# Performance work log

Hardware: AMD Instinct MI355X
Metric: run time of the kernel (lower is better)

The kernel has to match this reference:

```python
"""Hybrid decoder trunk: DEPTH layers, each with sandwich-normalised parallel token mixers followed by a sandwich-normalised SwiGLU FFN.

Three token mixers read the same RMS-normalised input through one combined input projection:
  A) multi-head latent attention (low-rank q / kv latents, decoupled shared rotary key),
  B) short gated depthwise convolution y = B * conv3(C * x_in),
  C) forgetting attention (softmax logits plus cumulative log forget-gate bias).
Each branch is projected to D_MODEL, the branches are merged with per-channel sigmoid gates
computed from the input, then one output projection. 16 learned meta tokens are prepended
before layer 0 and removed at the end.

Inputs : x (BATCH, SEQ, D_MODEL) float32 plus per-layer parameters (leading DEPTH axis).
Output : (BATCH, SEQ, D_MODEL).
"""
import jax, jax.numpy as jnp
from jax import lax
import numpy as np

D_MODEL = 2048
BATCH = 4
SEQ = 2048
DEPTH = 4

N_META = 16
BLOCK = 128
EPS = 1e-6
NEG_INF = -1e30
ROPE_THETA = 10000.0
MLA_HEADS = 8
MLA_Q_RANK = 512
MLA_KV_RANK = 512
MLA_NOPE = 128
MLA_ROPE = 64
MLA_V = 128
CONV_WIDTH = 1024
CONV_K = 3
FOX_HEADS = 8
FOX_HEAD_DIM = 128
FORGET_BIAS_MEAN = 2.0
N_BRANCH = 3
BRANCH_WIDTH = 1024
D_FF = -(-8 * D_MODEL // (3 * 256)) * 256
FOX_WIDTH = FOX_HEADS * FOX_HEAD_DIM
IN_SPLITS = (MLA_Q_RANK, MLA_KV_RANK, MLA_ROPE,
             CONV_WIDTH, CONV_WIDTH, CONV_WIDTH,
             FOX_WIDTH, FOX_WIDTH, FOX_WIDTH, FOX_HEADS,
             N_BRANCH * D_MODEL)
D_IN = sum(IN_SPLITS)


def _split_points():
    return [int(v) for v in np.cumsum(IN_SPLITS)[:-1]]


def rms_norm(x, g):
    xf = x.astype(jnp.float32)
    y = xf * lax.rsqrt(jnp.mean(xf * xf, axis=-1, keepdims=True) + EPS) * g.astype(jnp.float32)
    return y.astype(x.dtype)


def rope_tables(length):
    inv_freq = 1.0 / (ROPE_THETA ** (jnp.arange(0, MLA_ROPE, 2, dtype=jnp.float32) / MLA_ROPE))
    ang = jnp.arange(length, dtype=jnp.float32)[:, None] * inv_freq[None, :]
    return jnp.cos(ang)[:, None, :], jnp.sin(ang)[:, None, :]


def apply_rope(x, cos, sin):
    xf = x.astype(jnp.float32)
    x1, x2 = xf[..., : MLA_ROPE // 2], xf[..., MLA_ROPE // 2:]
    return jnp.concatenate([x1 * cos - x2 * sin, x1 * sin + x2 * cos], axis=-1).astype(x.dtype)


def to_heads(t, n_heads):
    b, l, _ = t.shape
    return t.reshape(b, l, n_heads, -1).transpose(0, 2, 1, 3)


def blocked_causal_attention(q, k, v, scale, decay=None):
    """Causal softmax attention swept over 128-query blocks.
    q, k: (B, H, L, dk); v: (B, H, L, dv); decay: optional (B, H, L) float32 cumulative
    log forget gates c, adding c[t] - c[s] to logit[t, s].
    The sequence is front-padded so real tokens start on a block boundary and the
    meta tokens form a leading partial block; padded keys are masked."""
    b, h, l, _ = q.shape
    pad = (-l) % BLOCK
    padw = ((0, 0), (0, 0), (pad, 0), (0, 0))
    qp, kp, vp = jnp.pad(q, padw), jnp.pad(k, padw), jnp.pad(v, padw)
    lp = l + pad
    nb = lp // BLOCK
    kpos = jnp.arange(lp)
    key_ok = kpos >= pad
    q_blocks = qp.reshape(b, h, nb, BLOCK, -1).transpose(2, 0, 1, 3, 4)
    dp = None if decay is None else jnp.pad(decay, ((0, 0), (0, 0), (pad, 0)))

    def attend(qi, i, di):
        s = jnp.einsum('bhqd,bhkd->bhqk', qi, kp, preferred_element_type=jnp.float32) * scale
        if di is not None:
            s = s + (di[..., :, None] - dp[:, :, None, :])
        qpos = i * BLOCK + jnp.arange(BLOCK)
        mask = (kpos[None, :] <= qpos[:, None]) & key_ok[None, :]
        p = jax.nn.softmax(jnp.where(mask, s, NEG_INF), axis=-1).astype(vp.dtype)
        return jnp.einsum('bhqk,bhkd->bhqd', p, vp)

    idx = jnp.arange(nb)
    if decay is None:
        out = lax.map(lambda a: attend(a[0], a[1], None), (q_blocks, idx))
    else:
        d_blocks = dp.reshape(b, h, nb, BLOCK).transpose(2, 0, 1, 3)
        out = lax.map(lambda a: attend(a[0], a[1], a[2]), (q_blocks, idx, d_blocks))
    out = out.transpose(1, 2, 0, 3, 4).reshape(b, h, lp, -1)
    return out[:, :, pad:]


def hybrid_mixer(h, w_in, b_forget, g_q_lat, g_kv_lat, w_uq, w_ukv, conv_w, w_branch, w_out, cos, sin):
    b, l, _ = h.shape
    proj = h @ w_in
    (c_q, c_kv, k_pe, conv_b, conv_c, conv_x,
     f_q, f_k, f_v, f_logit, gate_logit) = jnp.split(proj, _split_points(), axis=-1)

    q = (rms_norm(c_q, g_q_lat) @ w_uq).reshape(b, l, MLA_HEADS, MLA_NOPE + MLA_ROPE)
    q_nope, q_pe = q[..., :MLA_NOPE], apply_rope(q[..., MLA_NOPE:], cos, sin)
    kv = (rms_norm(c_kv, g_kv_lat) @ w_ukv).reshape(b, l, MLA_HEADS, MLA_NOPE + MLA_V)
    k_nope, v_a = kv[..., :MLA_NOPE], kv[..., MLA_NOPE:]
    k_pe = apply_rope(k_pe[:, :, None, :], cos, sin)
    q_a = jnp.concatenate([q_nope, q_pe], axis=-1)
    k_a = jnp.concatenate([k_nope, jnp.broadcast_to(k_pe, (b, l, MLA_HEADS, MLA_ROPE))], axis=-1)
    o_a = blocked_causal_attention(q_a.transpose(0, 2, 1, 3), k_a.transpose(0, 2, 1, 3),
                                   v_a.transpose(0, 2, 1, 3), (MLA_NOPE + MLA_ROPE) ** -0.5)
    o_a = o_a.transpose(0, 2, 1, 3).reshape(b, l, MLA_HEADS * MLA_V)

    u = conv_c * conv_x
    u = lax.conv_general_dilated(u, conv_w[:, None, :].astype(u.dtype), window_strides=(1,),
                                 padding=[(CONV_K - 1, 0)], dimension_numbers=('NWC', 'WIO', 'NWC'),
                                 feature_group_count=CONV_WIDTH)
    o_b = conv_b * u

    log_f = jax.nn.log_sigmoid(f_logit.astype(jnp.float32) + b_forget.astype(jnp.float32))
    c = jnp.cumsum(log_f, axis=1).transpose(0, 2, 1)
    o_c = blocked_causal_attention(to_heads(f_q, FOX_HEADS), to_heads(f_k, FOX_HEADS),
                                   to_heads(f_v, FOX_HEADS), FOX_HEAD_DIM ** -0.5, decay=c)
    o_c = o_c.transpose(0, 2, 1, 3).reshape(b, l, FOX_WIDTH)

    o = jnp.stack([o_a, o_b, o_c], axis=2)
    y = jnp.einsum('blnw,nwd->blnd', o, w_branch)
    gates = jax.nn.sigmoid(gate_logit.astype(jnp.float32)).astype(h.dtype).reshape(b, l, N_BRANCH, D_MODEL)
    merged = jnp.sum(gates * y, axis=2)
    return merged @ w_out


def swiglu(h, w_ffn_in, w_ffn_out):
    g, u = jnp.split(h @ w_ffn_in, 2, axis=-1)
    return (jax.nn.silu(g) * u) @ w_ffn_out


def setup_inputs(seed: int = 0) -> dict:
    key = jax.random.key(seed)
    ks = jax.random.split(key, 18)
    f32 = jnp.float32

    def dense(k, shape, fan_in):
        return jax.random.normal(k, shape, f32) * fan_in ** -0.5

    def gain(k, shape):
        return 1.0 + 0.05 * jax.random.normal(k, shape, f32)

    return {
        "x": jax.random.normal(ks[0], (BATCH, SEQ, D_MODEL), f32),
        "meta": jax.random.normal(ks[1], (N_META, D_MODEL), f32),
        "w_in": dense(ks[2], (DEPTH, D_MODEL, D_IN), D_MODEL),
        "b_forget": FORGET_BIAS_MEAN + 0.1 * jax.random.normal(ks[3], (DEPTH, FOX_HEADS), f32),
        "g_q_lat": gain(ks[4], (DEPTH, MLA_Q_RANK)),
        "g_kv_lat": gain(ks[5], (DEPTH, MLA_KV_RANK)),
        "w_uq": dense(ks[6], (DEPTH, MLA_Q_RANK, MLA_HEADS * (MLA_NOPE + MLA_ROPE)), MLA_Q_RANK),
        "w_ukv": dense(ks[7], (DEPTH, MLA_KV_RANK, MLA_HEADS * (MLA_NOPE + MLA_V)), MLA_KV_RANK),
        "conv_w": dense(ks[8], (DEPTH, CONV_K, CONV_WIDTH), CONV_K),
        "w_branch": dense(ks[9], (DEPTH, N_BRANCH, BRANCH_WIDTH, D_MODEL), BRANCH_WIDTH),
        "w_out": dense(ks[10], (DEPTH, D_MODEL, D_MODEL), D_MODEL),
        "w_ffn_in": dense(ks[11], (DEPTH, D_MODEL, 2 * D_FF), D_MODEL),
        "w_ffn_out": dense(ks[12], (DEPTH, D_FF, D_MODEL), D_FF),
        "g_mix_pre": gain(ks[13], (DEPTH, D_MODEL)),
        "g_mix_post": gain(ks[14], (DEPTH, D_MODEL)),
        "g_ffn_pre": gain(ks[15], (DEPTH, D_MODEL)),
        "g_ffn_post": gain(ks[16], (DEPTH, D_MODEL)),
    }


def reference(x, meta, w_in, b_forget, g_q_lat, g_kv_lat, w_uq, w_ukv, conv_w, w_branch, w_out,
              w_ffn_in, w_ffn_out, g_mix_pre, g_mix_post, g_ffn_pre, g_ffn_post):
    b, s, _ = x.shape
    length = N_META + s
    h = jnp.concatenate([jnp.broadcast_to(meta[None].astype(x.dtype), (b, N_META, D_MODEL)), x], axis=1)
    cos, sin = rope_tables(length)
    for layer in range(DEPTH):
        hn = rms_norm(h, g_mix_pre[layer])
        mix = hybrid_mixer(hn, w_in[layer], b_forget[layer], g_q_lat[layer], g_kv_lat[layer],
                           w_uq[layer], w_ukv[layer], conv_w[layer], w_branch[layer], w_out[layer], cos, sin)
        h = h + rms_norm(mix, g_mix_post[layer])
        hn = rms_norm(h, g_ffn_pre[layer])
        h = h + rms_norm(swiglu(hn, w_ffn_in[layer], w_ffn_out[layer]), g_ffn_post[layer])
    return h[:, N_META:]
```

## Files before the change

kernel.hip:

```cpp
#include <hip/hip_runtime.h>
#include <cstdio>
#include <cstdint>

#ifndef MK_ONE_LAUNCH
#define MK_ONE_LAUNCH 1
#endif
#ifndef FAST_GEMM
#define FAST_GEMM 1
#endif
#ifndef FAST_ATTN
#define FAST_ATTN 1
#endif

#define GAS __attribute__((address_space(1)))
#define LAS __attribute__((address_space(3)))
typedef unsigned short bf16_t;
typedef short bf16x8 __attribute__((ext_vector_type(8)));
typedef float f32x4 __attribute__((ext_vector_type(4)));
typedef float f32x2 __attribute__((ext_vector_type(2)));
typedef unsigned u32x4 __attribute__((ext_vector_type(4)));
typedef unsigned u32x2 __attribute__((ext_vector_type(2)));
typedef __bf16 bf16x2_t __attribute__((ext_vector_type(2)));

constexpr int DM = 2048, NBATCH = 4, SEQ = 2048, DEPTH = 4, NMETA = 16, LSEQ = SEQ + NMETA;
constexpr int MREAL = NBATCH * SEQ;
constexpr int MTOK = MREAL + NBATCH * NMETA;
constexpr int MP = 8448, NPM = MP / 256;
constexpr int DIN = 13384, N1 = 13568, N1T = N1 / 256;
constexpr int DFF = 5632, NH = 8, HQK = 192;
constexpr float EPS = 1e-6f;
constexpr int PC_CQ = 0, PC_CKV = 512, PC_MISC = 1024, PC_CONVB = 1280, PC_CONVC = 2304, PC_CONVX = 3328, PC_FQ = 4352, PC_FK = 5376, PC_FV = 6400, PC_GATE = 7424;
constexpr int CBLD = 2112;

constexpr size_t al256(size_t x) { return (x + 255) & ~(size_t)255; }
constexpr size_t WS_CTL = 0, CTL_ZERO_BYTES = 1u << 20;
constexpr size_t SZ_W1 = (size_t)N1 * DM * 2, SZ_WUQ = (size_t)1536 * 512 * 2, SZ_WUKV = (size_t)2048 * 512 * 2, SZ_WBR = (size_t)DM * 3072 * 2,
                 SZ_WOUT = (size_t)DM * DM * 2, SZ_WF1 = (size_t)2 * DFF * DM * 2, SZ_WF2 = (size_t)DM * DFF * 2;
constexpr size_t WO_W1 = 0, WO_WUQ = WO_W1 + SZ_W1, WO_WUKV = WO_WUQ + SZ_WUQ, WO_WBR = WO_WUKV + SZ_WUKV, WO_WOUT = WO_WBR + SZ_WBR,
                 WO_WF1 = WO_WOUT + SZ_WOUT, WO_WF2 = WO_WF1 + SZ_WF1, W_LAYER = WO_WF2 + SZ_WF2;
constexpr size_t WS_W = CTL_ZERO_BYTES;
constexpr size_t WS_H = al256(WS_W + DEPTH * W_LAYER);
constexpr size_t WS_HN = al256(WS_H + (size_t)MP * DM * 4);
// ... 20 lines not shown
__device__ __forceinline__ unsigned cvtpk(float lo, float hi) { f32x2 v = {lo, hi}; bf16x2_t b = __builtin_convertvector(v, bf16x2_t); return __builtin_bit_cast(unsigned, b); }
__device__ __forceinline__ float bf2f(unsigned short u) { return __uint_as_float((unsigned)u << 16); }
__device__ __forceinline__ float bflo(unsigned w) { return __uint_as_float(w << 16); }
__device__ __forceinline__ float bfhi(unsigned w) { return __uint_as_float(w & 0xffff0000u); }
__device__ __forceinline__ float wave_sum(float v) {
#pragma unroll
    for (int o = 1; o < 64; o <<= 1) v += __shfl_xor(v, o);
    return v;
}
__device__ __forceinline__ float wave_max(float v) {
#pragma unroll
    for (int o = 1; o < 64; o <<= 1) v = fmaxf(v, __shfl_xor(v, o));
    return v;
}
__device__ __forceinline__ float sigmoidf_(float x) { return __builtin_amdgcn_rcpf(1.0f + __builtin_amdgcn_exp2f(-1.4426950408889634f * x)); }
__device__ __forceinline__ int row_of(int b, int t) { return t < NMETA ? MREAL + b * NMETA + t : b * SEQ + t - NMETA; }
__device__ __forceinline__ int t_of(int r) { return r < MREAL ? NMETA + (r & (SEQ - 1)) : (r < MTOK ? ((r - MREAL) & (NMETA - 1)) : 0); }
#define LDS_WAIT() asm volatile("s_waitcnt lgkmcnt(0)" ::: "memory")
#define VM_WAIT() asm volatile("s_waitcnt vmcnt(0)" ::: "memory")

#define XB_TMO      128
#define XB_XCNT(j)  (256  + 64 * (j))
#define XB_XSUB(j)  (1280 + 64 * (j))
#define XB_XGEN(j)  (2304 + 64 * (j))
#define XB_TOP      3328
#define XB_TOPGEN   3392
#define XCD_BAR_WORDS 3456
#define XB_SPIN_CAP (1u << 18)
__device__ __forceinline__ unsigned xb_ld(unsigned* p)              { return __hip_atomic_load(p, __ATOMIC_RELAXED, __HIP_MEMORY_SCOPE_AGENT); }
__device__ __forceinline__ unsigned xb_add(unsigned* p, unsigned v) { return __hip_atomic_fetch_add(p, v, __ATOMIC_RELAXED, __HIP_MEMORY_SCOPE_AGENT); }
__device__ __forceinline__ unsigned xb_xcc_id() { return (unsigned)__builtin_amdgcn_s_getreg((3 << 11) | 20) & 0xFu; }
#define XB_SPIN(cond, bar) do { unsigned _sp = 0; while (cond) { __builtin_amdgcn_s_sleep(1); \
// ... 70 lines not shown
        else { L -= NPM * 8; tile_decode(L, NPM, 6, u.pm, u.pn); u.tag = 1; u.A = Aq + (size_t)u.pm * 256 * 1024; u.B = Bq + (size_t)u.pn * 256 * 1024; }
        return true;
    }
};
struct SchedG3 {
    const char* A; const char* B; int G, c;
    __device__ __forceinline__ bool next(int i, Unit& u) const {
        const int br = i % 3, L = (i / 3) * G + c; if (L >= NPM * 8) return false;
        tile_decode(L, NPM, 8, u.pm, u.pn); u.tag = br;
        u.A = A + ((size_t)u.pm * 256 * 3072 + br * 1024) * 2; u.B = B + ((size_t)u.pn * 256 * 3072 + br * 1024) * 2; return true;
    }
};

__device__ __forceinline__ void st_bf4(bf16_t* p, f32x4 v) { u32x2 w; w.x = cvtpk(v[0], v[1]); w.y = cvtpk(v[2], v[3]); *(u32x2*)p = w; }
struct EpiG1 {
    bf16_t* proj; float* misc;
    __device__ __forceinline__ void operator()(int, int row, int pn, int cj, f32x4 lo, f32x4 hi) const {
        if (pn >= PC_GATE / 256) {
#pragma unroll
            for (int e = 0; e < 4; ++e) { lo[e] = sigmoidf_(lo[e]); hi[e] = sigmoidf_(hi[e]); }
        }
        bf16_t* p = proj + (size_t)row * N1 + pn * 256 + cj;
        st_bf4(p, lo); st_bf4(p + 128, hi);
        if (pn == PC_MISC / 256) *(f32x4*)(misc + (size_t)row * 128 + cj) = lo;
    }
};
struct EpiG2 {
    bf16_t* qa; bf16_t* ka; bf16_t* va; const float* rope;
    __device__ __forceinline__ void qcols(int row, int col, f32x4 v) const {
        const int h = col / HQK, j = col - h * HQK;
        if (j >= 128) {
            const int i0 = (j - 128) >> 1; const float* rp = rope + ((size_t)t_of(row) * 32 + i0) * 2;
            const f32x4 cs = *(const f32x4*)rp;
            v = (f32x4){v[0] * cs[0] - v[1] * cs[1], v[0] * cs[1] + v[1] * cs[0], v[2] * cs[2] - v[3] * cs[3], v[2] * cs[3] + v[3] * cs[2]};
        }
        st_bf4(qa + (size_t)row * 1536 + col, v);
    }
    __device__ __forceinline__ void operator()(int tag, int row, int pn, int cj, f32x4 lo, f32x4 hi) const {
        if (tag == 0) { st_bf4(ka + (size_t)row * 1536 + pn * HQK + cj, lo); st_bf4(va + (size_t)row * 1024 + pn * 128 + cj, hi); }
        else { qcols(row, pn * 256 + cj, lo); qcols(row, pn * 256 + 128 + cj, hi); }
    }
};
struct EpiG3 {
    const bf16_t* proj; float* part; bf16_t* merged;
    __device__ __forceinline__ void one(int tag, int row, int col, f32x4 v) const {
        const u32x2 g = *(const u32x2*)(proj + (size_t)row * N1 + PC_GATE + tag * DM + col);
        v = (f32x4){v[0] * bflo(g.x), v[1] * bfhi(g.x), v[2] * bflo(g.y), v[3] * bfhi(g.y)};
        float* pp = part + (size_t)row * DM + col;
        if (tag > 0) v += *(const f32x4*)pp;
        if (tag < 2) *(f32x4*)pp = v; else st_bf4(merged + (size_t)row * DM + col, v);
    }
    __device__ __forceinline__ void operator()(int tag, int row, int pn, int cj, f32x4 lo, f32x4 hi) const { one(tag, row, pn * 256 + cj, lo); one(tag, row, pn * 256 + 128 + cj, hi); }
};
struct EpiF32 {
    float* out;
    __device__ __forceinline__ void operator()(int, int row, int pn, int cj, f32x4 lo, f32x4 hi) const {
        float* p = out + (size_t)row * DM + pn * 256 + cj; *(f32x4*)p = lo; *(f32x4*)(p + 128) = hi;
    }
};
struct EpiG5 {
    bf16_t* act;
    __device__ __forceinline__ void operator()(int, int row, int pn, int cj, f32x4 lo, f32x4 hi) const {
        f32x4 v;
#pragma unroll
        for (int e = 0; e < 4; ++e) v[e] = lo[e] * sigmoidf_(lo[e]) * hi[e];
        st_bf4(act + (size_t)row * DFF + pn * 128 + cj, v);
    }
};

template <class EF, class Sched>
__device__ __forceinline__ void gemm_simple(int K, int lda, int ldb, const Sched& S, const EF& E) {
    const int tid = threadIdx.x, wid = tid >> 6, lane = tid & 63, wr = wid >> 2, q = wid & 3, fr = lane & 15, fq = lane >> 4;
    Unit u;
#pragma unroll 1
    for (int i = 0; S.next(i, u); ++i) {
        const bf16_t* Ab = (const bf16_t*)u.A; const bf16_t* Bb = (const bf16_t*)u.B;
#pragma unroll 1
        for (int rb = 0; rb < 8; ++rb) {
            const int rloc = wr * 128 + rb * 16 + fr;
            f32x4 acc[4] = {};
            const bf16_t* ap = Ab + (size_t)rloc * lda + fq * 8;
            const bf16_t* bp[4];
#pragma unroll
            for (int n = 0; n < 4; ++n) bp[n] = Bb + (size_t)((n >> 1) * 128 + q * 32 + (n & 1) * 16 + fr) * ldb + fq * 8;
#pragma unroll 2
            for (int k = 0; k < K; k += 32) {
                const bf16x8 a = *(const bf16x8*)(ap + k);
#pragma unroll
                for (int n = 0; n < 4; ++n) { const bf16x8 b = *(const bf16x8*)(bp[n] + k); acc[n] = __builtin_amdgcn_mfma_f32_16x16x32_bf16(b, a, acc[n], 0, 0, 0); }
            }
            const int row = u.pm * 256 + rloc;
#pragma unroll
            for (int n = 0; n < 2; ++n) E(u.tag, row, u.pn, q * 32 + n * 16 + 4 * fq, acc[n], acc[2 + n]);
        }
    }
// ... 61 lines not shown
            PG8_LDB(B0, 1, 0); PG8_LDB(B1, 1, 1); PG8_SCHED; PG8_LDA(At, 1, 0); PG8_STAGE(PG8_SA(0, 1), a2 + hstepA, voffA);
            PG8_WAIT_V(8); PG8_WAIT_L(0); PG8_BAR; PG8_MMA(0, 0, At, B0); PG8_MMA(0, 1, At, B1); PG8_BAR; PG8_SCHED;
            PG8_LDA(At, 1, 1); PG8_STAGE(PG8_SB(1, 0), b3, voffB); PG8_STAGE(PG8_SB(1, 1), b3 + hstepB, voffB); PG8_STAGE(PG8_SA(1, 0), a3, voffA);
            PG8_WAIT_V(8); PG8_WAIT_L(0); PG8_BAR; PG8_MMA(1, 0, At, B0); PG8_MMA(1, 1, At, B1); PG8_BAR; PG8_SCHED;
        }
        if constexpr (ALIGN_EPI) { if (wr == 0) PG8_BAR; }
        {
#pragma unroll
            for (int ai = 0; ai < 2; ++ai)
#pragma unroll
                for (int m = 0; m < 4; ++m) { const int row = cur.pm * 256 + ai * HALF + wr * 64 + m * 16 + fr;
#pragma unroll
                    for (int n = 0; n < 2; ++n) E(cur.tag, row, cur.pn, wc * 32 + n * 16 + 4 * fq, acc[ai][0][m][n], acc[ai][1][m][n]); }
        }
        if (!has_next) break;
#pragma unroll
        for (int a = 0; a < 2; ++a)
#pragma unroll
            for (int b = 0; b < 2; ++b)
#pragma unroll
                for (int m = 0; m < 4; ++m)
#pragma unroll
                    for (int n = 0; n < 2; ++n) acc[a][b][m][n] = (f32x4){0.f, 0.f, 0.f, 0.f};
        cur = nxt; cA = nA; cB = nB; ++ui;
        if constexpr (ALIGN_EPI) { if (wr == 1) PG8_BAR; }
    }
    PG8_WAIT_V(0);
    if constexpr (!ALIGN_EPI) { if (wr == 0) PG8_BAR; }
    PG8_BAR;
#undef PG8_SA
#undef PG8_SB
#undef PG8_STAGE
#undef PG8_LDA
#undef PG8_LDB
#undef PG8_MMA
#undef PG8_WAIT_V
#undef PG8_WAIT_L
#undef PG8_BAR
#undef PG8_SCHED
}
}

template <class EF, class Sched>
__device__ __forceinline__ void run_gemm(LAS unsigned char* lds, int K, int lda, int ldb, const Sched& S, const EF& E) {
#if FAST_GEMM
    pg8::gemm_phase<EF, Sched, true>(lds, K, lda, ldb, S, E);
#else
    gemm_simple<EF, Sched>(K, lda, ldb, S, E);
#endif
}

__device__ __forceinline__ int perm_col(int kind, int n) {
    if (kind == 0) {
        if (n < 1024) return n;
        if (n < 1280) { const int j = n - 1024; return j < 64 ? 1024 + j : (j < 72 ? 7232 + (j - 64) : -1); }
        if (n < PC_FQ) return 1088 + (n - 1280);
        if (n < PC_GATE) return 4160 + (n - PC_FQ);
        return 7240 + (n - PC_GATE);
    }
    if (kind == 1) {
        const int h = n / HQK, j = n - h * HQK; if (j < 128) return n; const int p = j - 128; return h * HQK + 128 + (p >> 1) + 32 * (p & 1);
    }
    if (kind == 2) {
        const int tl = n >> 8, j = n & 255; return j < 128 ? tl * 128 + j : DFF + tl * 128 + (j - 128);
// ... 48 lines not shown
__device__ __forceinline__ void p0_rope(float* rope, int gtid, int ngt) {
    for (int idx = gtid; idx < LSEQ * 32; idx += ngt) {
        const int t = idx >> 5, i = idx & 31;
        double pwd = 1.0; for (int e = 0; e < i; ++e) pwd *= 1.3335214321633240;
        const float pw = (float)pwd;
        const float inv = 1.0f / pw;
        const float ang = (float)t * inv;
        float c, s; sincos_d((double)ang, c, s);
        rope[idx * 2] = c; rope[idx * 2 + 1] = s;
    }
}

__device__ __forceinline__ void t_norm(int mode, bool last, const Ins& in, float* H, const float* MIX, bf16_t* HN, float* out, const float* gpost, const float* gpre, int gw, int NGW, int lane) {
    asm volatile("" : "+v"(lane));
#pragma unroll 1
    for (int r = gw; r < MP; r += NGW) {
        f32x4 v[8];
        if (mode == 0) {
            const float* src = r < MREAL ? in.x + (size_t)r * DM : (r < MTOK ? in.meta + (size_t)((r - MREAL) & 15) * DM : nullptr);
#pragma unroll
            for (int j = 0; j < 8; ++j) v[j] = src ? *(const f32x4*)(src + 256 * j + 4 * lane) : (f32x4){0.f, 0.f, 0.f, 0.f};
        } else {
            f32x4 m[8]; float ss = 0.f;
#pragma unroll
            for (int j = 0; j < 8; ++j) { m[j] = *(const f32x4*)(MIX + (size_t)r * DM + 256 * j + 4 * lane); ss += (m[j][0] * m[j][0] + m[j][1] * m[j][1]) + (m[j][2] * m[j][2] + m[j][3] * m[j][3]); }
            const float rstd = 1.0f / sqrtf(wave_sum(ss) * (1.0f / DM) + EPS);
#pragma unroll
            for (int j = 0; j < 8; ++j) { const f32x4 g = *(const f32x4*)(gpost + 256 * j + 4 * lane); const f32x4 hb = *(const f32x4*)(H + (size_t)r * DM + 256 * j + 4 * lane); v[j] = hb + (m[j] * rstd) * g; }
        }
        if (last) {
            if (r < MREAL) {
#pragma unroll
                for (int j = 0; j < 8; ++j) *(f32x4*)(out + (size_t)r * DM + 256 * j + 4 * lane) = v[j];
            }
            continue;
        }
// ... 17 lines not shown
#pragma unroll
            for (int c = 0; c < 33; ++c) scr[c * 64 + lane] = x[c];
        }
        LDS_WAIT(); asm volatile("" ::: "memory");
        float carry = 0.f;
#pragma unroll 1
        for (int c = 0; c < 33; ++c) { const int t = c * 64 + lane; const float xv = scr[c * 64 + lane];
            float lf = fminf(xv, 0.f) - log1pf(expf(-fabsf(xv))); if (t >= LSEQ) lf = 0.f;
#pragma unroll
            for (int o = 1; o < 64; o <<= 1) { const float y = __shfl_up(lf, o); if (lane >= o) lf += y; }
            lf += carry; carry = __shfl(lf, 63);
            if (t < LSEQ) CB[gw * CBLD + t] = lf; }
    }
    const float* gq = in.g_q + l * 512; const float* gkv = in.g_kv + l * 512; const float* cw = in.conv_w + (size_t)l * 3 * 1024;
#pragma unroll 1
    for (int r = gw; r < MP; r += NGW) {
        {
            const int half = lane >> 5, c0 = (lane & 31) * 16;
            const bf16_t* src = PROJ + (size_t)r * N1 + half * 512 + c0;
            const u32x4 a = *(const u32x4*)src, b = *(const u32x4*)(src + 8);
            float v[16] = {bflo(a.x), bfhi(a.x), bflo(a.y), bfhi(a.y), bflo(a.z), bfhi(a.z), bflo(a.w), bfhi(a.w), bflo(b.x), bfhi(b.x), bflo(b.y), bfhi(b.y), bflo(b.z), bfhi(b.z), bflo(b.w), bfhi(b.w)};
            float ss = 0.f;
#pragma unroll
            for (int e = 0; e < 16; ++e) ss += v[e] * v[e];
#pragma unroll
            for (int o = 1; o < 32; o <<= 1) ss += __shfl_xor(ss, o);
            const float rstd = 1.0f / sqrtf(ss * (1.0f / 512.0f) + EPS);
            const float* g = (half ? gkv : gq) + c0;
            u32x4 o0, o1;
            o0.x = cvtpk(v[0] * rstd * g[0], v[1] * rstd * g[1]); o0.y = cvtpk(v[2] * rstd * g[2], v[3] * rstd * g[3]); o0.z = cvtpk(v[4] * rstd * g[4], v[5] * rstd * g[5]); o0.w = cvtpk(v[6] * rstd * g[6], v[7] * rstd * g[7]);
            o1.x = cvtpk(v[8] * rstd * g[8], v[9] * rstd * g[9]); o1.y = cvtpk(v[10] * rstd * g[10], v[11] * rstd * g[11]); o1.z = cvtpk(v[12] * rstd * g[12], v[13] * rstd * g[13]); o1.w = cvtpk(v[14] * rstd * g[14], v[15] * rstd * g[15]);
            bf16_t* dst = (half ? CKVN : CQN) + (size_t)r * 512 + c0;
            *(u32x4*)dst = o0; *(u32x4*)(dst + 8) = o1;
        }
        if (r >= MTOK) continue;
        const int t = t_of(r), b = r < MREAL ? (r >> 11) : ((r - MREAL) >> 4);
        if (lane < 32) {
            const float x1 = MISC[(size_t)r * 128 + lane], x2 = MISC[(size_t)r * 128 + 32 + lane];
            const f32x2 cs = *(const f32x2*)(rope + ((size_t)t * 32 + lane) * 2);
            const unsigned w = cvtpk(x1 * cs[0] - x2 * cs[1], x1 * cs[1] + x2 * cs[0]);
#pragma unroll
            for (int h = 0; h < NH; ++h) *(unsigned*)(KA + (size_t)r * 1536 + h * HQK + 128 + 2 * lane) = w;
        }
        {
            const int c0 = lane * 16; float acc[16];
#pragma unroll
            for (int e = 0; e < 16; ++e) acc[e] = 0.f;
#pragma unroll
            for (int kk = 0; kk < 3; ++kk) {
                const int tt = t - 2 + kk; if (tt < 0) continue;
                const size_t rr = (size_t)row_of(b, tt);
// ... 3 lines not shown
                const unsigned cc[8] = {c0v.x, c0v.y, c0v.z, c0v.w, c1v.x, c1v.y, c1v.z, c1v.w}; const unsigned xx[8] = {x0v.x, x0v.y, x0v.z, x0v.w, x1v.x, x1v.y, x1v.z, x1v.w};
#pragma unroll
                for (int e = 0; e < 8; ++e) { acc[2 * e] += w[2 * e] * (bflo(cc[e]) * bflo(xx[e])); acc[2 * e + 1] += w[2 * e + 1] * (bfhi(cc[e]) * bfhi(xx[e])); }
            }
            const u32x4 b0v = *(const u32x4*)(PROJ + (size_t)r * N1 + PC_CONVB + c0), b1v = *(const u32x4*)(PROJ + (size_t)r * N1 + PC_CONVB + c0 + 8);
            const unsigned bb[8] = {b0v.x, b0v.y, b0v.z, b0v.w, b1v.x, b1v.y, b1v.z, b1v.w};
            unsigned o[8];
#pragma unroll
            for (int e = 0; e < 8; ++e) o[e] = cvtpk(bflo(bb[e]) * acc[2 * e], bfhi(bb[e]) * acc[2 * e + 1]);
            bf16_t* dst = OCAT + (size_t)r * 3072 + 1024 + c0;
            *(u32x4*)dst = (u32x4){o[0], o[1], o[2], o[3]}; *(u32x4*)(dst + 8) = (u32x4){o[4], o[5], o[6], o[7]};
        }
    }
}

__device__ __forceinline__ void attn_naive(LAS unsigned char* lds, const bf16_t* PROJ, const bf16_t* QA, const bf16_t* KA, const bf16_t* VA, const float* CB, bf16_t* OCAT, int tmax, int gw, int NGW, int wave, int lane) {
    asm volatile("" : "+v"(lane));
    LAS float* sc = (LAS float*)lds + wave * 2304; LAS float* qs = sc + 2112;
#pragma unroll 1
    for (int it = gw; it < 2 * NBATCH * NH * tmax; it += NGW) {
        const int t = it % tmax; const int r_ = it / tmax; const int h = r_ & 7, b = (r_ >> 3) & 3, ty = r_ >> 5;
        const int row = row_of(b, t); const int dk = ty ? 128 : HQK;
        const bf16_t* qp = ty ? PROJ + (size_t)row * N1 + PC_FQ + h * 128 : QA + (size_t)row * 1536 + h * HQK;
        const bf16_t* kbase = ty ? PROJ + PC_FK + h * 128 : KA + h * HQK; const int ldk = ty ? N1 : 1536;
        const bf16_t* vbase = ty ? PROJ + PC_FV + h * 128 : VA + h * 128; const int ldv = ty ? N1 : 1024;
        const float scale = ty ? 0.08838834764831845f : 0.07216878364870323f;
        const float* cb = CB + (b * NH + h) * CBLD;
        for (int d = lane; d < dk; d += 64) qs[d] = bf2f(qp[d]);
        LDS_WAIT(); asm volatile("" ::: "memory");
        const float ct = ty ? cb[t] : 0.f;
        float mx = -1e30f;
#pragma unroll 1
        for (int s = lane; s <= t; s += 64) {
            const bf16_t* kp = kbase + (size_t)row_of(b, s) * ldk; float dot = 0.f;
#pragma unroll 4
            for (int d8 = 0; d8 < dk; d8 += 8) { const u32x4 kv = *(const u32x4*)(kp + d8);
// ... 242 lines not shown
    for (int r = 0; r < 16; ++r) { const int orow = crow(r, hi);
#pragma unroll
        for (int d0 = 0; d0 < 4; ++d0) { const float v = o[d0][r] * rli[r]; const float vn = __shfl_xor(v, 1);
            if ((r32 & 1) == 0) *(unsigned*)(Ow + (size_t)orow * ldo + d0 * 32 + r32) = cvtpk_a(v, vn); } }
    __syncthreads();
}
}

__device__ __forceinline__ void attn_fast(char* lds, const bf16_t* PROJ, const bf16_t* QA, const bf16_t* KA, const bf16_t* VA, const float* CB, bf16_t* OCAT, int vcu, int G) {
    for (int v = vcu; v < NBATCH * NH * 8; v += G) {
        const int bh = v >> 3, qb = v & 7, b = bh >> 3, h = bh & 7;
#ifndef FA_ONLY
#define FA_ONLY 3
#endif
        if (FA_ONLY & 1) {
            fa::Blk B; const size_t r0 = (size_t)b * SEQ + qb * 256, rm = (size_t)MREAL + b * NMETA;
            B.Q = QA + r0 * 1536 + h * HQK; B.Kr = KA + ((size_t)b * SEQ) * 1536 + h * HQK - (size_t)64 * 1536; B.Km = KA + rm * 1536 + h * HQK;
            B.Vr = VA + ((size_t)b * SEQ) * 1024 + h * 128 - (size_t)64 * 1024; B.Vm = VA + rm * 1024 + h * 128; B.cbr = nullptr; B.cbm = nullptr;
            B.O = OCAT + r0 * 3072 + h * 128; B.P0 = 64 + qb * 256;
            int tl = threadIdx.x; asm volatile("" : "+v"(tl));
            fa::Seam<192> S; fa::fa_prime<192, false>(tl, B, 1536, 1536, 1024, lds, S, 0.f);
            fa::fa_block_sb<192, false>(tl, B, 1536, 1024, 3072, lds, S, 0.07216878364870323f, 0.f);
        }
        if (FA_ONLY & 2) {
            const int qf = 7 - qb; fa::Blk B; const size_t r0 = (size_t)b * SEQ + qf * 256, rm = (size_t)MREAL + b * NMETA;
            B.Q = PROJ + r0 * N1 + PC_FQ + h * 128; B.Kr = PROJ + ((size_t)b * SEQ) * N1 + PC_FK + h * 128 - (size_t)64 * N1; B.Km = PROJ + rm * N1 + PC_FK + h * 128;
            B.Vr = PROJ + ((size_t)b * SEQ) * N1 + PC_FV + h * 128 - (size_t)64 * N1; B.Vm = PROJ + rm * N1 + PC_FV + h * 128;
            B.cbm = CB + bh * CBLD; B.cbr = CB + bh * CBLD - 48;
            B.O = OCAT + r0 * 3072 + 2048 + h * 128; B.P0 = 64 + qf * 256;
            int tl = threadIdx.x; asm volatile("" : "+v"(tl));
            fa::Seam<128> S; fa::fa_prime<128, true>(tl, B, N1, N1, N1, lds, S, -11.313708498984761f);
            fa::fa_block<128, true>(tl, B, B, N1, N1, N1, 3072, lds, S, 0.08838834764831845f, -11.313708498984761f);
        }
    }
}

struct Args { const float* in[17]; float* out; unsigned char* ws; int ph_lo, ph_hi; };
__global__ void __launch_bounds__(NTHREADS, 2) fwd(Args args) {
    extern __shared__ __attribute__((aligned(16))) unsigned char lds_raw[];
    LAS unsigned char* lds = (LAS unsigned char*)lds_raw;
// ... 6 lines not shown
    Ins in; in.x = args.in[0]; in.meta = args.in[1]; in.w_in = args.in[2]; in.b_forget = args.in[3]; in.g_q = args.in[4]; in.g_kv = args.in[5]; in.w_uq = args.in[6]; in.w_ukv = args.in[7];
    in.conv_w = args.in[8]; in.w_branch = args.in[9]; in.w_out = args.in[10]; in.w_f1 = args.in[11]; in.w_f2 = args.in[12]; in.g_mix_pre = args.in[13]; in.g_mix_post = args.in[14]; in.g_ffn_pre = args.in[15]; in.g_ffn_post = args.in[16];
    float* H = (float*)(ws + WS_H); bf16_t* HN = (bf16_t*)(ws + WS_HN); bf16_t* PROJ = (bf16_t*)(ws + WS_PROJ); float* MISC = (float*)(ws + WS_MISC);
    bf16_t* CQN = (bf16_t*)(ws + WS_CQN); bf16_t* CKVN = (bf16_t*)(ws + WS_CKVN); bf16_t* QA = (bf16_t*)(ws + WS_QA); bf16_t* KA = (bf16_t*)(ws + WS_KA); bf16_t* VA = (bf16_t*)(ws + WS_VA);
    float* CB = (float*)(ws + WS_CB); bf16_t* OCAT = (bf16_t*)(ws + WS_OCAT); float* MIXF = (float*)(ws + WS_MIXF); bf16_t* MERGED = (bf16_t*)(ws + WS_MERGED); bf16_t* ACT = (bf16_t*)(ws + WS_ACT);
    float* ROPE = (float*)(ws + WS_ROPE);

    for (int u = tid; u < (LDS_BYTES - RING_BYTES) / 4; u += NTHREADS) ((LAS unsigned*)(lds + RING_BYTES))[u] = 0u;
    __syncthreads();
    const int lo = args.ph_lo, hi = args.ph_hi;
    XcdBarrier bar; bar.bar = (unsigned*)(ws + WS_CTL) + 4096; bar.x = 0; bar.st = nullptr;
    if (hi - lo > 1) bar = xcd_barrier_post((unsigned*)(ws + WS_CTL) + 4096, MISCW + 8);
#ifndef SKIPMASK
#define SKIPMASK 0
#endif
#define IN(k) (lo <= (k) && (k) < hi && !((SKIPMASK >> ((k) == 0 ? 0 : 1 + ((k) - 1) % 10)) & 1))
#define SEAM(k) do { if (IN(k) && IN((k) + 1)) xcd_barrier(bar); } while (0)

    if (IN(0)) {
        p0_weights(in, ws, lds, gw, NGW, wave, lane);
        p0_rope(ROPE, bid * NTHREADS + tid, G * NTHREADS);
        t_norm(0, false, in, H, nullptr, HN, nullptr, nullptr, in.g_mix_pre, gw, NGW, lane);
    }
    SEAM(0);
#pragma unroll 1
    for (int l = 0; l < DEPTH; ++l) {
        const int pb = 1 + 10 * l;
        const unsigned char* wl = ws + WS_W + (size_t)l * W_LAYER;
        if (IN(pb + 0)) {
            SchedPlain S{(const char*)HN, (const char*)(wl + WO_W1), DM, DM, N1T, G, bid}; EpiG1 E{PROJ, MISC};
            run_gemm(lds, DM, DM, DM, S, E);
        }
        SEAM(pb + 0);
        if (IN(pb + 1)) t1_phase(l, in, PROJ, MISC, CQN, CKVN, KA, OCAT, CB, ROPE, (LAS float*)(lds + wave * 16384), gw, NGW, lane);
        SEAM(pb + 1);
        if (IN(pb + 2)) {
            SchedG2 S{(const char*)CKVN, (const char*)(wl + WO_WUKV), (const char*)CQN, (const char*)(wl + WO_WUQ), G, bid}; EpiG2 E{QA, KA, VA, ROPE};
            run_gemm(lds, 512, 512, 512, S, E);
        }
        SEAM(pb + 2);
        if (IN(pb + 3)) {
#if FAST_ATTN
            attn_fast((char*)lds_raw, PROJ, QA, KA, VA, CB, OCAT, vcu, G);
            attn_naive(lds, PROJ, QA, KA, VA, CB, OCAT, NMETA, gw, NGW, wave, lane);
#else
            attn_naive(lds, PROJ, QA, KA, VA, CB, OCAT, LSEQ, gw, NGW, wave, lane);
#endif
        }
        SEAM(pb + 3);
        if (IN(pb + 4)) {
            SchedG3 S{(const char*)OCAT, (const char*)(wl + WO_WBR), G, bid}; EpiG3 E{PROJ, MIXF, MERGED};
            run_gemm(lds, 1024, 3072, 3072, S, E);
        }
        SEAM(pb + 4);
        if (IN(pb + 5)) {
            SchedPlain S{(const char*)MERGED, (const char*)(wl + WO_WOUT), DM, DM, 8, G, bid}; EpiF32 E{MIXF};
            run_gemm(lds, DM, DM, DM, S, E);
        }
        SEAM(pb + 5);
        if (IN(pb + 6)) t_norm(1, false, in, H, MIXF, HN, nullptr, in.g_mix_post + l * DM, in.g_ffn_pre + l * DM, gw, NGW, lane);
        SEAM(pb + 6);
        if (IN(pb + 7)) {
            SchedPlain S{(const char*)HN, (const char*)(wl + WO_WF1), DM, DM, 2 * DFF / 256, G, bid}; EpiG5 E{ACT};
            run_gemm(lds, DM, DM, DM, S, E);
        }
        SEAM(pb + 7);
        if (IN(pb + 8)) {
            SchedPlain S{(const char*)ACT, (const char*)(wl + WO_WF2), DFF, DFF, 8, G, bid}; EpiF32 E{MIXF};
            run_gemm(lds, DFF, DFF, DFF, S, E);
        }
        SEAM(pb + 8);
        if (IN(pb + 9)) t_norm(1, l == DEPTH - 1, in, H, MIXF, HN, args.out, in.g_ffn_post + l * DM, in.g_mix_pre + (l + 1 < DEPTH ? l + 1 : 0) * DM, gw, NGW, lane);
        SEAM(pb + 9);
    }
#undef IN
#undef SEAM
}

extern "C" void kernel_launch(void* const* d_in, const int* in_sizes, int n_in, void* d_out, int out_size, void* d_ws, size_t ws_size, hipStream_t stream) {
    static int grid = 0;
    if (grid == 0) {
        if (n_in != 17 || out_size != MREAL * DM || ws_size < WS_END) { fprintf(stderr, "kernel_launch: unexpected shapes: n_in %d out %d ws %zu (need %zu)\n", n_in, out_size, ws_size, (size_t)WS_END); grid = -1; return; }
        int dev = 0, cus = 0, per_cu = 0;
        if (hipGetDevice(&dev) != hipSuccess || hipDeviceGetAttribute(&cus, hipDeviceAttributeMultiprocessorCount, dev) != hipSuccess) { grid = -1; return; }
// ... 18 lines not shown
```

Before: 7.576 ms.

## Deduplicate meta-token rows across batch and compute them with a skinny GEMM

```diff
diff --git a/kernel.hip b/kernel.hip
--- a/kernel.hip
+++ b/kernel.hip
@@ -24,8 +24,8 @@
 
 constexpr int DM = 2048, NBATCH = 4, SEQ = 2048, DEPTH = 4, NMETA = 16, LSEQ = SEQ + NMETA;
 constexpr int MREAL = NBATCH * SEQ;
-constexpr int MTOK = MREAL + NBATCH * NMETA;
-constexpr int MP = 8448, NPM = MP / 256;
+constexpr int MTOK = MREAL + NMETA;
+constexpr int MP = MREAL + 64, NPM = MREAL / 256;
 constexpr int DIN = 13384, N1 = 13568, N1T = N1 / 256;
 constexpr int DFF = 5632, NH = 8, HQK = 192;
 constexpr float EPS = 1e-6f;
@@ -76,8 +76,8 @@
     return v;
 }
 __device__ __forceinline__ float sigmoidf_(float x) { return __builtin_amdgcn_rcpf(1.0f + __builtin_amdgcn_exp2f(-1.4426950408889634f * x)); }
-__device__ __forceinline__ int row_of(int b, int t) { return t < NMETA ? MREAL + b * NMETA + t : b * SEQ + t - NMETA; }
-__device__ __forceinline__ int t_of(int r) { return r < MREAL ? NMETA + (r & (SEQ - 1)) : (r < MTOK ? ((r - MREAL) & (NMETA - 1)) : 0); }
+__device__ __forceinline__ int row_of(int b, int t) { return t < NMETA ? MREAL + t : b * SEQ + t - NMETA; }
+__device__ __forceinline__ int t_of(int r) { return r < MREAL ? NMETA + (r & (SEQ - 1)) : ((r - MREAL) & (NMETA - 1)); }
 #define LDS_WAIT() asm volatile("s_waitcnt lgkmcnt(0)" ::: "memory")
 #define VM_WAIT() asm volatile("s_waitcnt vmcnt(0)" ::: "memory")
 
@@ -178,11 +178,12 @@
 
 __device__ __forceinline__ void st_bf4(bf16_t* p, f32x4 v) { u32x2 w; w.x = cvtpk(v[0], v[1]); w.y = cvtpk(v[2], v[3]); *(u32x2*)p = w; }
 struct EpiG1 {
+    static constexpr bool CHAIN = false;
     bf16_t* proj; float* misc;
-    __device__ __forceinline__ void operator()(int, int row, int pn, int cj, f32x4 lo, f32x4 hi) const {
+    __device__ __forceinline__ void operator()(int, int row, int pn, int cj, f32x4& lo, f32x4& hi) const {
         if (pn >= PC_GATE / 256) {
 #pragma unroll
-            for (int e = 0; e < 4; ++e) { lo[e] = sigmoidf_(lo[e]); hi[e] = sigmoidf_(hi[e]); }
+            for (int e = 0; e < 4; ++e) { lo[e] = fmaxf(sigmoidf_(lo[e]), 7.888609052210118e-31f); hi[e] = fmaxf(sigmoidf_(hi[e]), 7.888609052210118e-31f); }
         }
         bf16_t* p = proj + (size_t)row * N1 + pn * 256 + cj;
         st_bf4(p, lo); st_bf4(p + 128, hi);
@@ -190,6 +191,7 @@
     }
 };
 struct EpiG2 {
+    static constexpr bool CHAIN = false;
     bf16_t* qa; bf16_t* ka; bf16_t* va; const float* rope;
     __device__ __forceinline__ void qcols(int row, int col, f32x4 v) const {
         const int h = col / HQK, j = col - h * HQK;
@@ -200,31 +202,36 @@
         }
         st_bf4(qa + (size_t)row * 1536 + col, v);
     }
-    __device__ __forceinline__ void operator()(int tag, int row, int pn, int cj, f32x4 lo, f32x4 hi) const {
+    __device__ __forceinline__ void operator()(int tag, int row, int pn, int cj, f32x4& lo, f32x4& hi) const {
         if (tag == 0) { st_bf4(ka + (size_t)row * 1536 + pn * HQK + cj, lo); st_bf4(va + (size_t)row * 1024 + pn * 128 + cj, hi); }
         else { qcols(row, pn * 256 + cj, lo); qcols(row, pn * 256 + 128 + cj, hi); }
     }
 };
 struct EpiG3 {
-    const bf16_t* proj; float* part; bf16_t* merged;
-    __device__ __forceinline__ void one(int tag, int row, int col, f32x4 v) const {
-        const u32x2 g = *(const u32x2*)(proj + (size_t)row * N1 + PC_GATE + tag * DM + col);
-        v = (f32x4){v[0] * bflo(g.x), v[1] * bfhi(g.x), v[2] * bflo(g.y), v[3] * bfhi(g.y)};
-        float* pp = part + (size_t)row * DM + col;
-        if (tag > 0) v += *(const f32x4*)pp;
-        if (tag < 2) *(f32x4*)pp = v; else st_bf4(merged + (size_t)row * DM + col, v);
-    }
-    __device__ __forceinline__ void operator()(int tag, int row, int pn, int cj, f32x4 lo, f32x4 hi) const { one(tag, row, pn * 256 + cj, lo); one(tag, row, pn * 256 + 128 + cj, hi); }
+    static constexpr bool CHAIN = true;
+    const bf16_t* proj; bf16_t* merged;
+    __device__ __forceinline__ void one(int tag, int row, int col, f32x4& v) const {
+        const bf16_t* gp = proj + (size_t)row * N1 + PC_GATE + tag * DM + col;
+        const u32x2 g = *(const u32x2*)gp;
+        f32x4 f = {bflo(g.x), bfhi(g.x), bflo(g.y), bfhi(g.y)};
+        if (tag < 2) { const u32x2 gn = *(const u32x2*)(gp + DM);
+            f = (f32x4){f[0] * __builtin_amdgcn_rcpf(bflo(gn.x)), f[1] * __builtin_amdgcn_rcpf(bfhi(gn.x)), f[2] * __builtin_amdgcn_rcpf(bflo(gn.y)), f[3] * __builtin_amdgcn_rcpf(bfhi(gn.y))}; }
+        v = v * f;
+        if (tag == 2) st_bf4(merged + (size_t)row * DM + col, v);
+    }
+    __device__ __forceinline__ void operator()(int tag, int row, int pn, int cj, f32x4& lo, f32x4& hi) const { one(tag, row, pn * 256 + cj, lo); one(tag, row, pn * 256 + 128 + cj, hi); }
 };
 struct EpiF32 {
+    static constexpr bool CHAIN = false;
     float* out;
-    __device__ __forceinline__ void operator()(int, int row, int pn, int cj, f32x4 lo, f32x4 hi) const {
+    __device__ __forceinline__ void operator()(int, int row, int pn, int cj, f32x4& lo, f32x4& hi) const {
         float* p = out + (size_t)row * DM + pn * 256 + cj; *(f32x4*)p = lo; *(f32x4*)(p + 128) = hi;
     }
 };
 struct EpiG5 {
+    static constexpr bool CHAIN = false;
     bf16_t* act;
-    __device__ __forceinline__ void operator()(int, int row, int pn, int cj, f32x4 lo, f32x4 hi) const {
+    __device__ __forceinline__ void operator()(int, int row, int pn, int cj, f32x4& lo, f32x4& hi) const {
         f32x4 v;
 #pragma unroll
         for (int e = 0; e < 4; ++e) v[e] = lo[e] * sigmoidf_(lo[e]) * hi[e];
@@ -243,6 +250,7 @@
         for (int rb = 0; rb < 8; ++rb) {
             const int rloc = wr * 128 + rb * 16 + fr;
             f32x4 acc[4] = {};
+            static_assert(!EF::CHAIN, "gemm_simple: no chained epilogues");
             const bf16_t* ap = Ab + (size_t)rloc * lda + fq * 8;
             const bf16_t* bp[4];
 #pragma unroll
@@ -334,6 +342,7 @@
                     for (int n = 0; n < 2; ++n) E(cur.tag, row, cur.pn, wc * 32 + n * 16 + 4 * fq, acc[ai][0][m][n], acc[ai][1][m][n]); }
         }
         if (!has_next) break;
+        if (!EF::CHAIN || cur.tag == 2) {
 #pragma unroll
         for (int a = 0; a < 2; ++a)
 #pragma unroll
@@ -342,6 +351,7 @@
                 for (int m = 0; m < 4; ++m)
 #pragma unroll
                     for (int n = 0; n < 2; ++n) acc[a][b][m][n] = (f32x4){0.f, 0.f, 0.f, 0.f};
+        }
         cur = nxt; cA = nA; cB = nB; ++ui;
         if constexpr (ALIGN_EPI) { if (wr == 1) PG8_BAR; }
     }
@@ -368,6 +378,38 @@
 #else
     gemm_simple<EF, Sched>(K, lda, ldb, S, E);
 #endif
+}
+
+template <class EF>
+__device__ __forceinline__ void skinny_gemm(LAS unsigned char* lds, const bf16_t* A, int lda, const bf16_t* Bt, int ldb, int K, int nitems, int nbr, int tag0, const EF& E, int G, int bid) {
+    int tid = threadIdx.x; asm volatile("" : "+v"(tid));
+    const int wid = __builtin_amdgcn_readfirstlane(tid >> 6), lane = tid & 63, fr = lane & 15, fq = lane >> 4;
+    LAS f32x4* red = (LAS f32x4*)lds;
+    const int kw = K / 8;
+#pragma unroll 1
+    for (int p = G - 1 - bid; p < nitems; p += G) {
+        const int pn = p >> 3, q = p & 7;
+        f32x4 tlo = {0.f, 0.f, 0.f, 0.f}, thi = {0.f, 0.f, 0.f, 0.f};
+#pragma unroll 1
+        for (int br = 0; br < nbr; ++br) {
+            const bf16_t* ap = A + (size_t)fr * lda + br * K + wid * kw + fq * 8;
+            const bf16_t* blo = Bt + (size_t)(pn * 256 + q * 16 + fr) * ldb + br * K + wid * kw + fq * 8;
+            const bf16_t* bhi = blo + (size_t)128 * ldb;
+            f32x4 alo = {0.f, 0.f, 0.f, 0.f}, ahi = {0.f, 0.f, 0.f, 0.f};
+#pragma unroll 4
+            for (int k = 0; k < kw; k += 32) { const bf16x8 a = *(const bf16x8*)(ap + k), b0 = *(const bf16x8*)(blo + k), b1 = *(const bf16x8*)(bhi + k);
+                alo = __builtin_amdgcn_mfma_f32_16x16x32_bf16(b0, a, alo, 0, 0, 0); ahi = __builtin_amdgcn_mfma_f32_16x16x32_bf16(b1, a, ahi, 0, 0, 0); }
+            red[(wid * 64 + lane) * 2] = alo; red[(wid * 64 + lane) * 2 + 1] = ahi;
+            __syncthreads();
+            if (wid == 0) {
+#pragma unroll
+                for (int w = 0; w < 8; ++w) { tlo += red[(w * 64 + lane) * 2]; thi += red[(w * 64 + lane) * 2 + 1]; }
+                E(tag0 + br, MREAL + fr, pn, q * 16 + 4 * fq, tlo, thi);
+                if (!EF::CHAIN) { tlo = (f32x4){0.f, 0.f, 0.f, 0.f}; thi = (f32x4){0.f, 0.f, 0.f, 0.f}; }
+            }
+            __syncthreads();
+        }
+    }
 }
 
 __device__ __forceinline__ int perm_col(int kind, int n) {
@@ -446,12 +488,12 @@
 __device__ __forceinline__ void t_norm(int mode, bool last, const Ins& in, float* H, const float* MIX, bf16_t* HN, float* out, const float* gpost, const float* gpre, int gw, int NGW, int lane) {
     asm volatile("" : "+v"(lane));
 #pragma unroll 1
-    for (int r = gw; r < MP; r += NGW) {
+    for (int r = gw; r < MTOK; r += NGW) {
         f32x4 v[8];
         if (mode == 0) {
-            const float* src = r < MREAL ? in.x + (size_t)r * DM : (r < MTOK ? in.meta + (size_t)((r - MREAL) & 15) * DM : nullptr);
-#pragma unroll
-            for (int j = 0; j < 8; ++j) v[j] = src ? *(const f32x4*)(src + 256 * j + 4 * lane) : (f32x4){0.f, 0.f, 0.f, 0.f};
+            const float* src = r < MREAL ? in.x + (size_t)r * DM : in.meta + (size_t)(r - MREAL) * DM;
+#pragma unroll
+            for (int j = 0; j < 8; ++j) v[j] = *(const f32x4*)(src + 256 * j + 4 * lane);
         } else {
             f32x4 m[8]; float ss = 0.f;
 #pragma unroll
@@ -499,7 +541,7 @@
     }
     const float* gq = in.g_q + l * 512; const float* gkv = in.g_kv + l * 512; const float* cw = in.conv_w + (size_t)l * 3 * 1024;
 #pragma unroll 1
-    for (int r = gw; r < MP; r += NGW) {
+    for (int r = gw; r < MTOK; r += NGW) {
         {
             const int half = lane >> 5, c0 = (lane & 31) * 16;
             const bf16_t* src = PROJ + (size_t)r * N1 + half * 512 + c0;
@@ -518,8 +560,7 @@
             bf16_t* dst = (half ? CKVN : CQN) + (size_t)r * 512 + c0;
             *(u32x4*)dst = o0; *(u32x4*)(dst + 8) = o1;
         }
-        if (r >= MTOK) continue;
-        const int t = t_of(r), b = r < MREAL ? (r >> 11) : ((r - MREAL) >> 4);
+        const int t = t_of(r), b = r < MREAL ? (r >> 11) : 0;
         if (lane < 32) {
             const float x1 = MISC[(size_t)r * 128 + lane], x2 = MISC[(size_t)r * 128 + 32 + lane];
             const f32x2 cs = *(const f32x2*)(rope + ((size_t)t * 32 + lane) * 2);
@@ -553,12 +594,12 @@
     }
 }
 
-__device__ __forceinline__ void attn_naive(LAS unsigned char* lds, const bf16_t* PROJ, const bf16_t* QA, const bf16_t* KA, const bf16_t* VA, const float* CB, bf16_t* OCAT, int tmax, int gw, int NGW, int wave, int lane) {
+__device__ __forceinline__ void attn_naive(LAS unsigned char* lds, const bf16_t* PROJ, const bf16_t* QA, const bf16_t* KA, const bf16_t* VA, const float* CB, bf16_t* OCAT, int tmax, int nb, int gw, int NGW, int wave, int lane) {
     asm volatile("" : "+v"(lane));
     LAS float* sc = (LAS float*)lds + wave * 2304; LAS float* qs = sc + 2112;
 #pragma unroll 1
-    for (int it = gw; it < 2 * NBATCH * NH * tmax; it += NGW) {
-        const int t = it % tmax; const int r_ = it / tmax; const int h = r_ & 7, b = (r_ >> 3) & 3, ty = r_ >> 5;
+    for (int it = gw; it < 2 * nb * NH * tmax; it += NGW) {
+        const int t = it % tmax; const int r_ = it / tmax; const int h = r_ & 7, b = (r_ >> 3) % nb, ty = (r_ >> 3) / nb;
         const int row = row_of(b, t); const int dk = ty ? 128 : HQK;
         const bf16_t* qp = ty ? PROJ + (size_t)row * N1 + PC_FQ + h * 128 : QA + (size_t)row * 1536 + h * HQK;
         const bf16_t* kbase = ty ? PROJ + PC_FK + h * 128 : KA + h * HQK; const int ldk = ty ? N1 : 1536;
@@ -831,7 +872,7 @@
 #define FA_ONLY 3
 #endif
         if (FA_ONLY & 1) {
-            fa::Blk B; const size_t r0 = (size_t)b * SEQ + qb * 256, rm = (size_t)MREAL + b * NMETA;
+            fa::Blk B; const size_t r0 = (size_t)b * SEQ + qb * 256, rm = (size_t)MREAL;
             B.Q = QA + r0 * 1536 + h * HQK; B.Kr = KA + ((size_t)b * SEQ) * 1536 + h * HQK - (size_t)64 * 1536; B.Km = KA + rm * 1536 + h * HQK;
             B.Vr = VA + ((size_t)b * SEQ) * 1024 + h * 128 - (size_t)64 * 1024; B.Vm = VA + rm * 1024 + h * 128; B.cbr = nullptr; B.cbm = nullptr;
             B.O = OCAT + r0 * 3072 + h * 128; B.P0 = 64 + qb * 256;
@@ -840,7 +881,7 @@
             fa::fa_block_sb<192, false>(tl, B, 1536, 1024, 3072, lds, S, 0.07216878364870323f, 0.f);
         }
         if (FA_ONLY & 2) {
-            const int qf = 7 - qb; fa::Blk B; const size_t r0 = (size_t)b * SEQ + qf * 256, rm = (size_t)MREAL + b * NMETA;
+            const int qf = 7 - qb; fa::Blk B; const size_t r0 = (size_t)b * SEQ + qf * 256, rm = (size_t)MREAL;
             B.Q = PROJ + r0 * N1 + PC_FQ + h * 128; B.Kr = PROJ + ((size_t)b * SEQ) * N1 + PC_FK + h * 128 - (size_t)64 * N1; B.Km = PROJ + rm * N1 + PC_FK + h * 128;
             B.Vr = PROJ + ((size_t)b * SEQ) * N1 + PC_FV + h * 128 - (size_t)64 * N1; B.Vm = PROJ + rm * N1 + PC_FV + h * 128;
             B.cbm = CB + bh * CBLD; B.cbr = CB + bh * CBLD - 48;
@@ -877,10 +918,15 @@
 #ifndef SKIPMASK
 #define SKIPMASK 0
 #endif
+#ifndef REPMASK
+#define REPMASK 0
+#endif
+#define REP(k) for (int rep_ = 0; rep_ < 1 + ((REPMASK >> ((k) == 0 ? 0 : 1 + ((k) - 1) % 10)) & 1); ++rep_)
 #define IN(k) (lo <= (k) && (k) < hi && !((SKIPMASK >> ((k) == 0 ? 0 : 1 + ((k) - 1) % 10)) & 1))
 #define SEAM(k) do { if (IN(k) && IN((k) + 1)) xcd_barrier(bar); } while (0)
 
-    if (IN(0)) {
+    if (IN(0)) REP(0) {
+        if (rep_) xcd_barrier(bar);
         p0_weights(in, ws, lds, gw, NGW, wave, lane);
         p0_rope(ROPE, bid * NTHREADS + tid, G * NTHREADS);
         t_norm(0, false, in, H, nullptr, HN, nullptr, nullptr, in.g_mix_pre, gw, NGW, lane);
@@ -890,47 +936,61 @@
     for (int l = 0; l < DEPTH; ++l) {
         const int pb = 1 + 10 * l;
         const unsigned char* wl = ws + WS_W + (size_t)l * W_LAYER;
-        if (IN(pb + 0)) {
+        if (IN(pb + 0)) REP(pb + 0) {
+            if (rep_) xcd_barrier(bar);
             SchedPlain S{(const char*)HN, (const char*)(wl + WO_W1), DM, DM, N1T, G, bid}; EpiG1 E{PROJ, MISC};
             run_gemm(lds, DM, DM, DM, S, E);
+            skinny_gemm(lds, HN + (size_t)MREAL * DM, DM, (const bf16_t*)(wl + WO_W1), DM, DM, N1 / 32, 1, 0, E, G, bid);
         }
         SEAM(pb + 0);
-        if (IN(pb + 1)) t1_phase(l, in, PROJ, MISC, CQN, CKVN, KA, OCAT, CB, ROPE, (LAS float*)(lds + wave * 16384), gw, NGW, lane);
+        if (IN(pb + 1)) REP(pb + 1) { if (rep_) xcd_barrier(bar); t1_phase(l, in, PROJ, MISC, CQN, CKVN, KA, OCAT, CB, ROPE, (LAS float*)(lds + wave * 16384), gw, NGW, lane); }
         SEAM(pb + 1);
-        if (IN(pb + 2)) {
+        if (IN(pb + 2)) REP(pb + 2) {
+            if (rep_) xcd_barrier(bar);
             SchedG2 S{(const char*)CKVN, (const char*)(wl + WO_WUKV), (const char*)CQN, (const char*)(wl + WO_WUQ), G, bid}; EpiG2 E{QA, KA, VA, ROPE};
             run_gemm(lds, 512, 512, 512, S, E);
+            skinny_gemm(lds, CKVN + (size_t)MREAL * 512, 512, (const bf16_t*)(wl + WO_WUKV), 512, 512, 2048 / 32, 1, 0, E, G, bid);
+            skinny_gemm(lds, CQN + (size_t)MREAL * 512, 512, (const bf16_t*)(wl + WO_WUQ), 512, 512, 1536 / 32, 1, 1, E, G, bid);
         }
         SEAM(pb + 2);
-        if (IN(pb + 3)) {
+        if (IN(pb + 3)) REP(pb + 3) {
+            if (rep_) xcd_barrier(bar);
 #if FAST_ATTN
             attn_fast((char*)lds_raw, PROJ, QA, KA, VA, CB, OCAT, vcu, G);
-            attn_naive(lds, PROJ, QA, KA, VA, CB, OCAT, NMETA, gw, NGW, wave, lane);
+            attn_naive(lds, PROJ, QA, KA, VA, CB, OCAT, NMETA, 1, gw, NGW, wave, lane);
 #else
-            attn_naive(lds, PROJ, QA, KA, VA, CB, OCAT, LSEQ, gw, NGW, wave, lane);
+            attn_naive(lds, PROJ, QA, KA, VA, CB, OCAT, LSEQ, NBATCH, gw, NGW, wave, lane);
 #endif
         }
         SEAM(pb + 3);
-        if (IN(pb + 4)) {
-            SchedG3 S{(const char*)OCAT, (const char*)(wl + WO_WBR), G, bid}; EpiG3 E{PROJ, MIXF, MERGED};
+        if (IN(pb + 4)) REP(pb + 4) {
+            if (rep_) xcd_barrier(bar);
+            SchedG3 S{(const char*)OCAT, (const char*)(wl + WO_WBR), G, bid}; EpiG3 E{PROJ, MERGED};
             run_gemm(lds, 1024, 3072, 3072, S, E);
+            skinny_gemm(lds, OCAT + (size_t)MREAL * 3072, 3072, (const bf16_t*)(wl + WO_WBR), 3072, 1024, DM / 32, 3, 0, E, G, bid);
         }
         SEAM(pb + 4);
-        if (IN(pb + 5)) {
+        if (IN(pb + 5)) REP(pb + 5) {
+            if (rep_) xcd_barrier(bar);
             SchedPlain S{(const char*)MERGED, (const char*)(wl + WO_WOUT), DM, DM, 8, G, bid}; EpiF32 E{MIXF};
             run_gemm(lds, DM, DM, DM, S, E);
+            skinny_gemm(lds, MERGED + (size_t)MREAL * DM, DM, (const bf16_t*)(wl + WO_WOUT), DM, DM, DM / 32, 1, 0, E, G, bid);
         }
         SEAM(pb + 5);
         if (IN(pb + 6)) t_norm(1, false, in, H, MIXF, HN, nullptr, in.g_mix_post + l * DM, in.g_ffn_pre + l * DM, gw, NGW, lane);
         SEAM(pb + 6);
-        if (IN(pb + 7)) {
+        if (IN(pb + 7)) REP(pb + 7) {
+            if (rep_) xcd_barrier(bar);
             SchedPlain S{(const char*)HN, (const char*)(wl + WO_WF1), DM, DM, 2 * DFF / 256, G, bid}; EpiG5 E{ACT};
             run_gemm(lds, DM, DM, DM, S, E);
+            skinny_gemm(lds, HN + (size_t)MREAL * DM, DM, (const bf16_t*)(wl + WO_WF1), DM, DM, 2 * DFF / 32, 1, 0, E, G, bid);
         }
         SEAM(pb + 7);
-        if (IN(pb + 8)) {
+        if (IN(pb + 8)) REP(pb + 8) {
+            if (rep_) xcd_barrier(bar);
             SchedPlain S{(const char*)ACT, (const char*)(wl + WO_WF2), DFF, DFF, 8, G, bid}; EpiF32 E{MIXF};
             run_gemm(lds, DFF, DFF, DFF, S, E);
+            skinny_gemm(lds, ACT + (size_t)MREAL * DFF, DFF, (const bf16_t*)(wl + WO_WF2), DFF, DFF, DM / 32, 1, 0, E, G, bid);
         }
         SEAM(pb + 8);
         if (IN(pb + 9)) t_norm(1, l == DEPTH - 1, in, H, MIXF, HN, args.out, in.g_ffn_post + l * DM, in.g_mix_pre + (l + 1 < DEPTH ? l + 1 : 0) * DM, gw, NGW, lane);
```

Result: faster. 6.674 ms (-11.9%).
